# Kernel optimization log

Measured on AMD Instinct MI355X. Metric: run time of the kernel, lower is better.

## Reference

```python
import math
import jax
import jax.numpy as jnp
from jax import lax
import numpy as np

D_MODEL = 1024
BATCH = 2
SEQ = 8192
DEPTH = 2

N_META = 16
BLOCK = 128
META_PAD = BLOCK - N_META
ROPE_THETA = 10000.0
LN_EPS = 1e-5
NEG = -1e30

DA_HEADS = 4
DA_DIM = 64
WB_HEADS = 8
WB_KV = 2
WB_DIM = 64
WINDOW = 128
MC_HEADS = 4
MC_QK = 128
MC_V = 128
CONV_W = 3
N_BRANCH = 3
BRANCH_W = 512
N_GROUPS = 4
EXP_PER_GROUP = 8
N_EXPERTS = N_GROUPS * EXP_PER_GROUP
TOP_K = 2
D_EXPERT = 512

A_Q = DA_HEADS * 2 * DA_DIM
A_K = DA_HEADS * 2 * DA_DIM
A_V = DA_HEADS * 2 * DA_DIM
B_Q = WB_HEADS * WB_DIM
B_K = WB_KV * WB_DIM
B_V = WB_KV * WB_DIM
C_Q = MC_HEADS * MC_QK
C_K = MC_HEADS * MC_QK
C_V = MC_HEADS * MC_V
C_O = MC_HEADS * MC_V
C_G = 4 * MC_HEADS
GATE_W = N_BRANCH * D_MODEL
SPLITS = (A_Q, A_K, A_V, B_Q, B_K, B_V, C_Q, C_K, C_V, C_O, C_G, GATE_W)
D_IN = sum(SPLITS)


F32 = jnp.float32


def layer_norm(x, g, b):
    x32 = x.astype(F32)
    mu = x32.mean(-1, keepdims=True)
    var = jnp.square(x32 - mu).mean(-1, keepdims=True)
    return ((x32 - mu) * lax.rsqrt(var + LN_EPS) * g.astype(F32) + b.astype(F32)).astype(x.dtype)


def rope_tables(length, dim):
    pos = jnp.arange(length, dtype=F32)
    inv = 1.0 / (ROPE_THETA ** (jnp.arange(0, dim, 2, dtype=F32) / dim))
    ang = pos[:, None] * inv[None, :]
    return jnp.cos(ang), jnp.sin(ang)


def apply_rope(x, cos, sin):
    shape = (cos.shape[0],) + (1,) * (x.ndim - 3) + (cos.shape[1],)
    c = cos.reshape(shape).astype(x.dtype)
    s = sin.reshape(shape).astype(x.dtype)
    x1, x2 = jnp.split(x, 2, axis=-1)
    return jnp.concatenate([x1 * c - x2 * s, x2 * c + x1 * s], axis=-1)


def pad_front(x, n, value=0.0):
    return jnp.pad(x, [(0, 0), (n, 0)] + [(0, 0)] * (x.ndim - 2), constant_values=value)


def diff_attention(q, k, v, lam, lam_init, norm_g):
    bsz, length = q.shape[:2]
    qp = pad_front(q, META_PAD)
    nb = qp.shape[1] // BLOCK
    qb = qp.reshape(bsz, nb, BLOCK, DA_HEADS, 2, DA_DIM).transpose(1, 0, 2, 3, 4, 5)
    scale = DA_DIM ** -0.5

    def one_block(qblk):
        s = jnp.einsum('bqhcd,bkhcd->bhcqk', qblk, k).astype(F32) * scale
        p = jax.nn.softmax(s, axis=-1)
        a = p[:, :, 0] - lam * p[:, :, 1]
        return jnp.einsum('bhqk,bkhe->bqhe', a.astype(v.dtype), v)

    o = lax.map(one_block, qb)
    o = o.transpose(1, 0, 2, 3, 4).reshape(bsz, nb * BLOCK, DA_HEADS, 2 * DA_DIM)[:, META_PAD:]
    o32 = o.astype(F32)
    o32 = o32 * lax.rsqrt(jnp.mean(jnp.square(o32), -1, keepdims=True) + LN_EPS) * norm_g.astype(F32) * (1.0 - lam_init)
    return o32.astype(v.dtype).reshape(bsz, length, A_V)


def windowed_gqa(q, k, v, sink):
    bsz, length = q.shape[:2]
    lp = length + META_PAD
    nb = lp // BLOCK
    grp = WB_HEADS // WB_KV
    qb = pad_front(q, META_PAD).reshape(bsz, nb, BLOCK, WB_KV, grp, WB_DIM)
    k_meta, v_meta = k[:, :N_META], v[:, :N_META]

    def band(t):
        tp = jnp.pad(t, [(0, 0), (META_PAD + BLOCK, BLOCK), (0, 0), (0, 0)])
        tp = tp.reshape(bsz, nb + 2, BLOCK, WB_KV, WB_DIM)
        return jnp.concatenate([tp[:, :-2], tp[:, 1:-1], tp[:, 2:]], axis=2)

    kb, vb = band(k), band(v)
    scale = WB_DIM ** -0.5
    s_band = jnp.einsum('bnqkgd,bnskd->bnkgqs', qb, kb).astype(F32) * scale
    s_meta = jnp.einsum('bnqkgd,bmkd->bnkgqm', qb, k_meta).astype(F32) * scale
    qidx = jnp.arange(nb)[:, None] * BLOCK + jnp.arange(BLOCK)[None, :]
    kidx = (jnp.arange(nb)[:, None] - 1) * BLOCK + jnp.arange(3 * BLOCK)[None, :]
    valid = ((kidx[:, None, :] >= BLOCK) & (kidx[:, None, :] < lp)
             & (jnp.abs(qidx[:, :, None] - kidx[:, None, :]) <= WINDOW))
    s_band = jnp.where(valid[None, :, None, None], s_band, NEG)
    s_sink = jnp.broadcast_to(sink.astype(F32).reshape(1, 1, WB_KV, grp, 1, 1), s_meta.shape[:-1] + (1,))
    p = jax.nn.softmax(jnp.concatenate([s_band, s_meta, s_sink], axis=-1), axis=-1)
    p_band = p[..., :3 * BLOCK].astype(v.dtype)
    p_meta = p[..., 3 * BLOCK:3 * BLOCK + N_META].astype(v.dtype)
    o = (jnp.einsum('bnkgqs,bnskd->bnqkgd', p_band, vb)
         + jnp.einsum('bnkgqm,bmkd->bnqkgd', p_meta, v_meta))
    return o.reshape(bsz, lp, B_Q)[:, META_PAD:]


def mlstm_direction(q, k, v, li, lf):
    bsz, lp, heads, dk = q.shape
    dv = v.shape[-1]
    nch = lp // BLOCK

    def chunks(t):
        return jnp.moveaxis(t.reshape((bsz, nch, BLOCK, heads) + t.shape[3:]), 3, 1)

    qc, kc, vc, lic, lfc = chunks(q), chunks(k), chunks(v), chunks(li), chunks(lf)
    b = jnp.cumsum(lfc, axis=-1)
    g = b[..., -1]
    a = g[..., None] - b + lic
    tril = jnp.tril(jnp.ones((BLOCK, BLOCK), dtype=bool))
    dmat = jnp.where(tril, b[..., :, None] - b[..., None, :] + lic[..., None, :], NEG)

    def step(carry, inp):
        c_st, n_st, m_st = carry
        k_i, v_i, a_i, g_i = inp
        m_new = jnp.maximum(g_i + m_st, a_i.max(-1))
        decay = jnp.exp(g_i + m_st - m_new)
        w = jnp.exp(a_i - m_new[..., None])
        c_new = decay[..., None, None] * c_st + jnp.einsum('bhc,bhcd,bhce->bhde', w, k_i, v_i)
        n_new = decay[..., None] * n_st + jnp.einsum('bhc,bhcd->bhd', w, k_i)
        return (c_new, n_new, m_new), (c_st, n_st, m_st)

    init = (jnp.zeros((bsz, heads, dk, dv), F32), jnp.zeros((bsz, heads, dk), F32), jnp.zeros((bsz, heads), F32))
    xs = (jnp.moveaxis(kc, 2, 0), jnp.moveaxis(vc, 2, 0), jnp.moveaxis(a, 2, 0), jnp.moveaxis(g, 2, 0))
    _, (c_prev, n_prev, m_prev) = lax.scan(step, init, xs)
    c_prev = jnp.moveaxis(c_prev, 0, 2)
    n_prev = jnp.moveaxis(n_prev, 0, 2)
    m_prev = jnp.moveaxis(m_prev, 0, 2)
    inter_log = b + m_prev[..., None]
    m_t = jnp.maximum(inter_log, dmat.max(-1))
    inter = jnp.exp(inter_log - m_t)
    s = jnp.einsum('bhncd,bhnsd->bhncs', qc, kc) * jnp.exp(dmat - m_t[..., None])
    num = inter[..., None] * jnp.einsum('bhncd,bhnde->bhnce', qc, c_prev) + jnp.einsum('bhncs,bhnse->bhnce', s, vc)
    den = inter * jnp.einsum('bhncd,bhnd->bhnc', qc, n_prev) + s.sum(-1)
    h = num / jnp.maximum(jnp.abs(den), jnp.exp(-m_t))[..., None]
    return jnp.moveaxis(h, 1, 3).reshape(bsz, lp, heads, dv)


def mlstm_mixer(cq, ck, cv, co, cg, conv_w, conv_b, gate_b, norm_g):
    bsz, length, _ = cq.shape
    qk = jnp.concatenate([cq, ck], axis=-1)
    qk = lax.conv_general_dilated(qk, conv_w[:, None, :].astype(qk.dtype), (1,), [(CONV_W // 2, CONV_W // 2)],
                                  dimension_numbers=('NWC', 'WIO', 'NWC'), feature_group_count=C_Q + C_K)
    qk = jax.nn.silu(qk + conv_b.astype(qk.dtype)).astype(F32)
    q = qk[..., :C_Q].reshape(bsz, length, MC_HEADS, MC_QK)
    k = qk[..., C_Q:].reshape(bsz, length, MC_HEADS, MC_QK) * (MC_QK ** -0.5)
    v = cv.astype(F32).reshape(bsz, length, MC_HEADS, MC_V)
    gates = (cg.astype(F32) + gate_b.astype(F32)).reshape(bsz, length, 4, MC_HEADS)
    li_f = gates[:, :, 0]
    lf_f = jax.nn.log_sigmoid(gates[:, :, 1])
    li_b = gates[:, :, 2]
    lf_b = jax.nn.log_sigmoid(gates[:, :, 3])
    qp, kp, vp = pad_front(q, META_PAD), pad_front(k, META_PAD), pad_front(v, META_PAD)
    h_f = mlstm_direction(qp, kp, vp, pad_front(li_f, META_PAD, NEG), pad_front(lf_f, META_PAD))

    def flip(t):
        return jnp.flip(t, axis=1)

    h_b = flip(mlstm_direction(flip(qp), flip(kp), flip(vp),
                               flip(pad_front(li_b, META_PAD, NEG)), flip(pad_front(lf_b, META_PAD))))
    h = h_f[:, META_PAD:] + h_b[:, META_PAD:]
    mu = h.mean(-1, keepdims=True)
    var = jnp.square(h - mu).mean(-1, keepdims=True)
    hn = (h - mu) * lax.rsqrt(var + LN_EPS) * norm_g.astype(F32).reshape(MC_HEADS, MC_V)
    return (hn.reshape(bsz, length, C_V) * jax.nn.sigmoid(co.astype(F32))).astype(cq.dtype)


def token_mixer(h, cos, sin, lam_init, w_in, conv_w, conv_b, gate_b, lam_q1, lam_k1, lam_q2, lam_k2,
                diff_g, sink, mlstm_g, w_branch, w_out):
    bsz, length, _ = h.shape
    z = h @ w_in
    cuts = np.cumsum(SPLITS)[:-1].tolist()
    aq, ak, av, bq, bk, bv, cq, ck, cv, co, cg, gz = jnp.split(z, cuts, axis=-1)
    qa = apply_rope(aq.reshape(bsz, length, DA_HEADS, 2, DA_DIM), cos, sin)
    ka = apply_rope(ak.reshape(bsz, length, DA_HEADS, 2, DA_DIM), cos, sin)
    va = av.reshape(bsz, length, DA_HEADS, 2 * DA_DIM)
    lam = (jnp.exp(jnp.sum(lam_q1.astype(F32) * lam_k1.astype(F32)))
           - jnp.exp(jnp.sum(lam_q2.astype(F32) * lam_k2.astype(F32))) + lam_init)
    out_a = diff_attention(qa, ka, va, lam, lam_init, diff_g)
    qb = apply_rope(bq.reshape(bsz, length, WB_HEADS, WB_DIM), cos, sin)
    kb = apply_rope(bk.reshape(bsz, length, WB_KV, WB_DIM), cos, sin)
    vb = bv.reshape(bsz, length, WB_KV, WB_DIM)
    out_b = windowed_gqa(qb, kb, vb, sink)
    out_c = mlstm_mixer(cq, ck, cv, co, cg, conv_w, conv_b, gate_b, mlstm_g)
    gates = jax.nn.sigmoid(gz.reshape(bsz, length, N_BRANCH, D_MODEL))
    merged = (gates[:, :, 0] * (out_a @ w_branch[0])
              + gates[:, :, 1] * (out_b @ w_branch[1])
              + gates[:, :, 2] * (out_c @ w_branch[2]))
    return merged @ w_out


def hier_moe(h, w_rg, b_rg, w_re, b_re, w_gate, w_up, w_down):
    bsz, length, dm = h.shape
    n_tok = bsz * length
    xf = h.reshape(n_tok, dm)
    g_logits = (xf @ w_rg).astype(F32) + b_rg.astype(F32)
    g_prob = jax.nn.softmax(g_logits, axis=-1)
    g_sel = jnp.argmax(g_logits, axis=-1)
    p_grp = jnp.max(g_prob, axis=-1)
    e_logits = ((xf @ w_re).astype(F32) + b_re.astype(F32)).reshape(n_tok, N_GROUPS, EXP_PER_GROUP)
    e_logits = e_logits[jnp.arange(n_tok), g_sel]
    top_v, top_i = lax.top_k(e_logits, TOP_K)
    w_tok = jax.nn.softmax(top_v, axis=-1) * p_grp[:, None]
    expert = g_sel[:, None].astype(jnp.int32) * EXP_PER_GROUP + top_i.astype(jnp.int32)
    n_assign = n_tok * TOP_K
    n_blocks = -(-(n_assign + N_EXPERTS * (BLOCK - 1)) // BLOCK)
# ... rest of the reference not shown
```

## Files before the change

### kernel.hip

```cpp
#include <hip/hip_runtime.h>
#include <stdint.h>

#define DI __device__ __forceinline__
typedef unsigned short bf16_t;
typedef __attribute__((ext_vector_type(8))) short bf16x8;
typedef __attribute__((ext_vector_type(16))) float f32x16;
typedef __attribute__((ext_vector_type(2))) float f32x2;
typedef __attribute__((ext_vector_type(4))) float f32x4;
typedef __attribute__((ext_vector_type(4))) unsigned u32x4;
typedef __attribute__((ext_vector_type(2))) unsigned u32x2;
typedef __attribute__((ext_vector_type(2))) __bf16 bf16x2v;
#define MFMA32(a, b, c) __builtin_amdgcn_mfma_f32_32x32x16_bf16((a), (b), (c), 0, 0, 0)

constexpr int NB = 2, SEQ = 8192, NMETA = 16, L = 8208, T = NB * L, TP = 16512, D = 1024;
constexpr int DIN = 7440, DINP = 7680;
constexpr int LPAD = 8320, NCH = 65, MPAD = 112, LK = 8256;
constexpr int NEXP = 32, CAP = 2 * T, HROWS = 2 * T + NEXP * 256;
constexpr int NT = 256;
constexpr int CSTR = 64;
constexpr float LN_EPS = 1e-5f;
constexpr float NEGF = -1e30f;
constexpr int SMEM_TQ = 65536 + 4096 + 64;
constexpr float ALPHA = 1.41421356237309515f;
constexpr float QSCALE = 0.125f * 1.44269504088896341f;
// ... 167 lines not shown
  const int nig = 8 * nN, gid = wgid / nig, fm = gid * 8, gsz = (nM - fm) < 8 ? (nM - fm) : 8;
  pm = fm + ((wgid % nig) % gsz); pn = (wgid % nig) / gsz; return true;
}
}

DI int ropep(int x) { const int d = x & 63; return (x & ~63) + 8 * ((d & 31) >> 2) + 4 * (d >> 5) + (d & 3); }
DI int wmap(int mode, int n) {
  if (mode == 1) {
    if (n < 512) return ropep(n);
    if (n < 1024) return 512 + ropep(n - 512);
    if (n < 1536) return 6400 + (n - 1024);
    if (n < 2048) return 1024 + ropep(n - 1536);
    if (n < 2176) return 1536 + ropep(n - 2048);
    if (n < 2304) return 6400 + 512 + (n - 2176);
    if (n < 2816) return 1664 + (n - 2304);
    if (n < 3328) return 2176 + (n - 2816);
    if (n < 3840) return 6400 + 640 + (n - 3328);
    if (n < 4352) return 2688 + (n - 3840);
    if (n < 4368) return 6272 + (n - 4352);
    return 3200 + (n - 4368);
  }
  if (mode == 2) return 8 * (n >> 2) + (n & 3);
  if (mode == 3) return 8 * (n >> 2) + 4 + (n & 3);
  return n;
}
struct CvJob { const float* src; bf16_t* dst; int K, N, mode, tk, tn; };
DI void cv_load(const CvJob& j, int tid, f32x4 (&v)[4]) {
  const int kk = tid >> 4, c4 = tid & 15, n = j.tn * 64 + 4 * c4;
  _Pragma("unroll") for (int i = 0; i < 4; ++i) {
    v[i] = mk4(0.f, 0.f, 0.f, 0.f);
    if (n < j.N) v[i] = *(const f32x4*)(j.src + (size_t)(j.tk * 64 + kk + 16 * i) * j.N + n);
  }
}
DI void cv_finish(const CvJob& j, int tid, const f32x4 (&v)[4], char* smem) {
  bf16_t* sT = (bf16_t*)smem;
  const int kk = tid >> 4, c4 = tid & 15;
  __syncthreads();
  _Pragma("unroll") for (int i = 0; i < 4; ++i) {
    const int k = kk + 16 * i;
    sT[(4 * c4 + 0) * 72 + k] = f2bf(v[i].x); sT[(4 * c4 + 1) * 72 + k] = f2bf(v[i].y);
    sT[(4 * c4 + 2) * 72 + k] = f2bf(v[i].z); sT[(4 * c4 + 3) * 72 + k] = f2bf(v[i].w);
  }
  __syncthreads();
  const int nn = tid >> 2, kc = tid & 3;
  const int ng = j.tn * 64 + nn;
  if (ng < j.N) {
    const u32x4 v0 = *(const u32x4*)(sT + nn * 72 + 16 * kc);
    const u32x4 v1 = *(const u32x4*)(sT + nn * 72 + 16 * kc + 8);
    bf16_t* d = j.dst + (size_t)wmap(j.mode, ng) * j.K + j.tk * 64 + 16 * kc;
    *(u32x4*)d = v0; *(u32x4*)(d + 8) = v1;
  }
}

constexpr int WS_TILES_IN = 16 * 117, WS_TILES_BR = 3 * 8 * 16, WS_TILES_OUT = 16 * 16;
constexpr int WS_TILES = WS_TILES_IN + WS_TILES_BR + WS_TILES_OUT;
DI CvJob ws_job(const Params& P, int l, int it) {
  CvJob j;
  if (it < WS_TILES_IN) { j.src = P.w_in + (size_t)l * D * DIN; j.K = D; j.N = DIN; j.dst = P.w_in_t; j.mode = 1; j.tk = it / 117; j.tn = it % 117; }
  else if (it < WS_TILES_IN + WS_TILES_BR) {
    const int q = it - WS_TILES_IN, i = q / 128, r = q % 128;
    j.src = P.w_branch + ((size_t)l * 3 + i) * 512 * 1024; j.K = 512; j.N = 1024; j.dst = P.w_br_t + (size_t)i * 1024 * 512; j.mode = 0; j.tk = r / 16; j.tn = r % 16;
  } else {
    const int q = it - WS_TILES_IN - WS_TILES_BR;
    j.src = P.w_out + (size_t)l * D * D; j.K = D; j.N = D; j.dst = P.w_out_t; j.mode = 0; j.tk = q / 16; j.tn = q % 16;
  }
  return j;
}
DI void phase_wconv_small(const Params& P, int l, char* smem, int bid, int nblk) {
  const int tid = otid();
  if (bid >= WS_TILES) return;
  CvJob j = ws_job(P, l, bid); f32x4 v[4];
  cv_load(j, tid, v);
  for (int it = bid; it < WS_TILES; it += nblk) {
    CvJob jn = j; f32x4 vn[4];
    _Pragma("unroll") for (int i = 0; i < 4; ++i) vn[i] = v[i];
    if (it + nblk < WS_TILES) { jn = ws_job(P, l, it + nblk); cv_load(jn, tid, vn); }
    cv_finish(j, tid, v, smem);
    j = jn;
    _Pragma("unroll") for (int i = 0; i < 4; ++i) v[i] = vn[i];
  }
}
constexpr int WE_TILES = NEXP * 384;
DI CvJob we_job(const Params& P, int l, int it) {
  const int e = it / 384, q = it % 384, which = q / 128, r = q % 128;
  const size_t eo = (size_t)l * NEXP + e;
  CvJob j;
  if (which == 0) { j.src = P.w_gate + eo * 1024 * 512; j.K = 1024; j.N = 512; j.dst = P.w_gu_t + (size_t)e * 1024 * 1024; j.mode = 2; j.tk = r / 8; j.tn = r % 8; }
  else if (which == 1) { j.src = P.w_up + eo * 1024 * 512; j.K = 1024; j.N = 512; j.dst = P.w_gu_t + (size_t)e * 1024 * 1024; j.mode = 3; j.tk = r / 8; j.tn = r % 8; }
  else { j.src = P.w_down + eo * 512 * 1024; j.K = 512; j.N = 1024; j.dst = P.w_dn_t + (size_t)e * 1024 * 512; j.mode = 0; j.tk = r / 16; j.tn = r % 16; }
  return j;
}
DI void phase_wconv_experts(const Params& P, int l, char* smem, int half, volatile __attribute__((address_space(3))) int* wgslot) {
  unsigned* ctr = P.ctl + (l * 8 + 6) * 16;
  const int tid = otid();
  for (;;) {
    __syncthreads();
    if (rtid() == 0) wgslot[0] = (int)__hip_atomic_fetch_add(ctr, 2u, __ATOMIC_RELAXED, __HIP_MEMORY_SCOPE_AGENT);
    __syncthreads();
    const int c0 = (wgslot[0] + half) * 8;
    if (c0 >= WE_TILES) break;
    CvJob j = we_job(P, l, c0); f32x4 v[4];
    cv_load(j, tid, v);
    for (int it = c0; it < c0 + 8; ++it) {
      CvJob jn = j; f32x4 vn[4];
      _Pragma("unroll") for (int i = 0; i < 4; ++i) vn[i] = v[i];
      if (it + 1 < c0 + 8) { jn = we_job(P, l, it + 1); cv_load(jn, tid, vn); }
      cv_finish(j, tid, v, smem);
      j = jn;
      _Pragma("unroll") for (int i = 0; i < 4; ++i) v[i] = vn[i];
    }
  }
}

DI void ln16(f32x4 (&v)[4], const float* g, const float* b, int lane) {
  float s = 0.f;
  _Pragma("unroll") for (int i = 0; i < 4; ++i) s += v[i].x + v[i].y + v[i].z + v[i].w;
  const float mu = wave_sum(s) * (1.f / 1024.f);
  float q = 0.f;
  _Pragma("unroll") for (int i = 0; i < 4; ++i) { v[i].x -= mu; v[i].y -= mu; v[i].z -= mu; v[i].w -= mu; q += v[i].x * v[i].x + v[i].y * v[i].y + v[i].z * v[i].z + v[i].w * v[i].w; }
  const float rs = rsqrtf(wave_sum(q) * (1.f / 1024.f) + LN_EPS);
  _Pragma("unroll") for (int i = 0; i < 4; ++i) {
    const f32x4 gg = ((const f32x4*)g)[lane + 64 * i], bb = ((const f32x4*)b)[lane + 64 * i];
    v[i].x = v[i].x * rs * gg.x + bb.x; v[i].y = v[i].y * rs * gg.y + bb.y; v[i].z = v[i].z * rs * gg.z + bb.z; v[i].w = v[i].w * rs * gg.w + bb.w;
  }
}
DI void store_row(const f32x4 (&v)[4], float* hf, bf16_t* hbf, int lane) {
  _Pragma("unroll") for (int i = 0; i < 4; ++i) {
    if (hf) ((f32x4*)hf)[lane + 64 * i] = v[i];
    if (hbf) { u32x2 u; u.x = pk2(v[i].x, v[i].y); u.y = pk2(v[i].z, v[i].w); ((u32x2*)hbf)[lane + 64 * i] = u; }
  }
}

DI void phase_prologue(const Params& P, int bid, int nblk) {
  const int tid = otid(), gtid = bid * NT + tid, gn = nblk * NT;
  for (int i = gtid; i < L * 32; i += gn) {
    const int pos = i >> 5, f = i & 31;
    const float e = (float)(2 * f) / 64.0f;
    const float pw = (float)pow(10000.0, (double)e);
    const float inv = 1.0f / pw;
    const float ang = (float)pos * inv;
    P.cs[i] = mk2((float)cos((double)ang), (float)sin((double)ang));
  }
  if (gtid < 2) {
    const int l = gtid;
    float s1 = 0.f, s2 = 0.f;
    for (int i = 0; i < 64; ++i) { s1 += P.lam_q1[l * 64 + i] * P.lam_k1[l * 64 + i]; s2 += P.lam_q2[l * 64 + i] * P.lam_k2[l * 64 + i]; }
    const float li = (float)(0.8 - 0.6 * exp(-0.3 * (double)l));
    P.lam[l] = expf(s1) - expf(s2) + li;
    P.lam[2 + l] = (float)(1.0 - (0.8 - 0.6 * exp(-0.3 * (double)l)));
  }
  const int lane = tid & 63, wv = (bid * NT + tid) >> 6, nwv = (nblk * NT) >> 6;
  for (int t = wv; t < T; t += nwv) {
    const int b = t >= L ? 1 : 0, pos = t - b * L;
    const float* src = pos < NMETA ? P.meta + (size_t)pos * D : P.x + ((size_t)b * SEQ + (pos - NMETA)) * D;
    f32x4 v[4];
    _Pragma("unroll") for (int i = 0; i < 4; ++i) v[i] = ((const f32x4*)src)[lane + 64 * i];
    ln16(v, P.ln_in_g, P.ln_in_b, lane);
    store_row(v, P.h + (size_t)t * D, P.hb + (size_t)t * D, lane);
  }
}
DI void phase_zero_pads(const Params& P, int bid, int nblk) {
  const int gtid = bid * NT + otid(), gn = nblk * NT;
  for (int i = gtid; i < 8 * 128 * (LK - L); i += gn) { const int r = i / (LK - L), cidx = i % (LK - L); P.vaT[(size_t)r * LK + L + cidx] = 0; }
  for (int i = gtid; i < 4 * 64 * (LK - L); i += gn) { const int r = i / (LK - L), cidx = i % (LK - L); P.vbT[(size_t)r * LK + L + cidx] = 0; }
  for (int i = gtid; i < 8 * 128 * MPAD; i += gn) { const int r = i / MPAD, cidx = i % MPAD; P.cvT[(size_t)r * LPAD + cidx] = 0; }
  for (int i = gtid; i < 8 * MPAD * 128; i += gn) { const int bh = i / (MPAD * 128), r = i % (MPAD * 128); P.qc[(size_t)bh * LPAD * 128 + r] = 0; P.kc[(size_t)bh * LPAD * 128 + r] = 0; }
  if (gtid < NEXP) P.counts[gtid * CSTR] = 0;
}

#define WT_FENCE() asm volatile("s_waitcnt lgkmcnt(0)" ::: "memory")
DI float logsigmoidf_(float x) { return fminf(x, 0.f) - log1pf(__expf(-fabsf(x))); }
DI void phase_mprep(const Params& P, int l, char* smem, int bid, int nblk) {
  const int tid = otid();
  float* sli = (float*)smem;
  float* slf = sli + 256;
  float* sb = slf + 256;
  float* sw = sb + 256;
  float* sred = sw + 256;
  float* sst = sred + 16 * 256;
  for (int it = bid; it < 8 * NCH; it += nblk) {
    const int bh = it < 8 * (NCH - 1) ? it / (NCH - 1) : it - 8 * (NCH - 1), n = it < 8 * (NCH - 1) ? 1 + it % (NCH - 1) : 0, b = bh >> 2, hh = bh & 3;
    __syncthreads();
    if (tid < 128) {
      const int p = 128 * n + tid, pos = p - MPAD;
      float lif = NEGF, lff = 0.f, lib = NEGF, lfb = 0.f;
      if (pos >= 0) {
        const float* g = P.cg + (size_t)(b * L + pos) * 16;
        const float* gb = P.gate_b + l * 16;
        lif = g[0 + hh] + gb[0 + hh]; lff = logsigmoidf_(g[4 + hh] + gb[4 + hh]);
        lib = g[8 + hh] + gb[8 + hh]; lfb = logsigmoidf_(g[12 + hh] + gb[12 + hh]);
      }
      sli[tid] = lif; sli[128 + tid] = lib; slf[tid] = lff; slf[128 + tid] = lfb;
    }
// ... 155 lines not shown
        f32x4 n0[SB], n1[SB]; float gg[SB], aa[SB];
        _Pragma("unroll") for (int k = 0; k < SB; ++k) {
          const int n = dir == 0 ? sb + k : NCH - 1 - sb - k;
          const size_t item = (size_t)seq * NCH + n;
          const float* np = P.nvec + item * 128 + e * 8;
          n0[k] = *(const f32x4*)np; n1[k] = *(const f32x4*)(np + 4);
          gg[k] = P.mstat[item * 4]; aa[k] = P.mstat[item * 4 + 1];
        }
        _Pragma("unroll") for (int k = 0; k < SB; ++k) {
          const int n = dir == 0 ? sb + k : NCH - 1 - sb - k;
          const size_t item = (size_t)seq * NCH + n;
          const float mn = fmaxf(gg[k] + m, aa[k]);
          const float decay = __expf(gg[k] + m - mn), f = __expf(aa[k] - mn);
          float* np = P.nvec + item * 128 + e * 8;
          *(f32x4*)np = mk4(nst[0], nst[1], nst[2], nst[3]); *(f32x4*)(np + 4) = mk4(nst[4], nst[5], nst[6], nst[7]);
          nst[0] = decay * nst[0] + f * n0[k].x; nst[1] = decay * nst[1] + f * n0[k].y; nst[2] = decay * nst[2] + f * n0[k].z; nst[3] = decay * nst[3] + f * n0[k].w;
          nst[4] = decay * nst[4] + f * n1[k].x; nst[5] = decay * nst[5] + f * n1[k].y; nst[6] = decay * nst[6] + f * n1[k].z; nst[7] = decay * nst[7] + f * n1[k].w;
          if (e == 0) P.mstat[item * 4 + 2] = m;
          m = mn;
        }
      }
    }
  }
}
DI void mout_item(const Params& P, int l, int it, char* smem) {
  const int tid = otid(), lane = tid & 63, w = tid >> 6, lr = lane & 31, lh = lane >> 5;
  const int bh = it / NCH, n = it % NCH, b = bh >> 2, hh = bh & 3;
  char* sK = smem;
  char* sV = smem + 32768;
  float* sb = (float*)(smem + 65536);
  float* sc = sb + 256;
  float* spm = sc + 256;
  float* snp = spm + 256;
  __syncthreads();
  {
    const int rin = lane >> 4, cpos = lane & 15;
    _Pragma("unroll") for (int i = 0; i < 16; ++i) {
      const int dir = i >> 3, R = (i & 7) * 4 + w, row = 4 * R + rin;
      const char* src = (const char*)(P.U + ((size_t)(dir * 8 + bh) * NCH + n) * 16384) + (size_t)row * 512 + (cpos ^ (row & 15)) * 32;
      __builtin_amdgcn_global_load_lds((const unsigned*)src, (lds_u32*)(smem + dir * 32768 + R * 1024), 16, 0, 0);
    }
  }
  {
    const int dir = tid >> 7, tau = tid & 127;
    const size_t base = ((size_t)dir * 8 + bh) * LPAD + 128 * n + tau;
    const float bb = P.bcum[base], li = P.ligate[base];
    sb[tid] = bb; sc[tid] = li - bb;
    snp[tid] = P.nvec[((size_t)(dir * 8 + bh) * NCH + n) * 128 + tau];
  }
  __syncthreads();
  if (w < 2) {
    const int i0 = w == 0 ? 2 * lane : 127 - 2 * lane, i1 = w == 0 ? 2 * lane + 1 : 126 - 2 * lane;
    const float e0 = sc[w * 128 + i0], e1 = sc[w * 128 + i1];
    const float p1 = fmaxf(e0, e1);
    float scan = p1;
    _Pragma("unroll") for (int d = 1; d < 64; d <<= 1) { const float tt = shfl_up_f(scan, d, lane); if (lane >= d) scan = fmaxf(scan, tt); }
    float excl = shfl_up_f(scan, 1, lane); if (lane == 0) excl = -3.0e38f;
    spm[w * 128 + i0] = fmaxf(excl, e0); spm[w * 128 + i1] = fmaxf(excl, p1);
  }
  __syncthreads();
  const int t = 32 * w + lr, p = 128 * n + t;
  bf16x8 qf[8];
  _Pragma("unroll") for (int ks = 0; ks < 8; ++ks) qf[ks] = ldfrag(P.qc + ((size_t)bh * LPAD + p) * 128 + 16 * ks + 8 * lh);
  f32x16 acc[2][4];
  float btv[2], mtv[2], den0[2];
  _Pragma("unroll") for (int dir = 0; dir < 2; ++dir) {
    const size_t item = (size_t)(dir * 8 + bh) * NCH + n;
// ... 266 lines not shown
        }
        float mx = s[0];
        _Pragma("unroll") for (int r = 1; r < 16; ++r) mx = fmaxf(mx, s[r]);
        if (__any(mx > DA_THR)) {
          asm volatile("; rare: move the softmax reference" ::: "memory");
          const float dlt = fmaxf(xmax32(mx), 0.f);
          const float al = fexp2(-dlt);
          m[c] += dlt; ls[c] *= al;
          _Pragma("unroll") for (int d = 0; d < 4; ++d) _Pragma("unroll") for (int r = 0; r < 16; ++r) O[c][d][r] *= al;
          _Pragma("unroll") for (int r = 0; r < 16; ++r) s[r] -= dlt;
        }
        float rsum = 0.f;
        _Pragma("unroll") for (int r = 0; r < 16; ++r) { const float pv = fexp2(s[r]); s[r] = pv; rsum += pv; }
        ls[c] += rsum;
        pf[c][0] = packfrag(s, 0); pf[c][1] = packfrag(s, 1);
      }
      _Pragma("unroll") for (int d = 0; d < 4; ++d) {
        const int vrow = 32 * d + lr;
        const char* vp = st + 16384 + vrow * 128;
        const bf16x8 v0 = *(const bf16x8*)(vp + (((kb * 4 + lh) ^ swz(vrow)) << 4));
        const bf16x8 v1 = *(const bf16x8*)(vp + (((kb * 4 + 2 + lh) ^ swz(vrow)) << 4));
        _Pragma("unroll") for (int c = 0; c < 2; ++c) { O[c][d] = MFMA32(v0, pf[c][0], O[c][d]); O[c][d] = MFMA32(v1, pf[c][1], O[c][d]); }
      }
    }
  }
#undef DA16_ISSUE
  _Pragma("unroll") for (int c = 0; c < 2; ++c) ls[c] = xsum32(ls[c]);
  dattn_finish(P, l, bh, q0, O, ls, lr, lh);
}
DI void dattn_combine(const Params& P, int l, int bh, char* smem) {
  const int tid = otid(), lane = tid & 63, w = tid >> 6, lr = lane & 31, lh = lane >> 5;
  f32x16 O[2][4];
  float m[2], ls[2];
  __syncthreads();
  for (int k = 0; k < 16; ++k) {
    const float* pb = (const float*)P.merged + (size_t)(bh + 8 * (w * 16 + k)) * DA_PART + lane;
    _Pragma("unroll") for (int c = 0; c < 2; ++c) {
      const float mb = pb[8192 + c * 64], lb = pb[8192 + 128 + c * 64];
      float fa, fb;
      if (k == 0) { m[c] = mb; ls[c] = lb; fa = 0.f; fb = 1.f; }
      else { const float M = fmaxf(m[c], mb); fa = fexp2(m[c] - M); fb = fexp2(mb - M); ls[c] = ls[c] * fa + lb * fb; m[c] = M; }
      _Pragma("unroll") for (int d = 0; d < 4; ++d) {
        const float* pp = pb + (c * 4 + d) * 1024;
        asm volatile("" : "+v"(pp));
        _Pragma("unroll") for (int r = 0; r < 16; ++r) {
          const float ov = pp[r * 64];
          O[c][d][r] = k == 0 ? ov : O[c][d][r] * fa + ov * fb;
        }
      }
    }
  }
  dattn_merge4(O, m, ls, smem, lane, w);
  if (w == 0) dattn_finish(P, l, bh, 8192, O, ls, lr, lh);
}

DI void swa_item(const Params& P, int l, int it, char* smem) {
  const int tid = otid(), lane = tid & 63, w = tid >> 6, lr = lane & 31, lh = lane >> 5;
  const int NQT = (L + 31) / 32;
  const int bk = it / NQT, qt = it % NQT, b = bk >> 1, kv = bk & 1, hq = kv * 4 + w;
  const int q0 = qt * 32;
  const int qi = min(q0 + lr, L - 1);
  bf16x8 qf[4];
  _Pragma("unroll") for (int ks = 0; ks < 4; ++ks) qf[ks] = ldfrag(P.qb + ((size_t)(b * 8 + hq) * L + qi) * 64 + 16 * ks + 8 * lh);
  f32x16 O[2]; O[0] = zero16(); O[1] = zero16();
  float m = P.sink[l * 8 + hq] * 1.44269504088896341f, ls = 1.f;
  const bf16_t* kbase = P.kb + (size_t)(b * 2 + kv) * L * 64;
  const bf16_t* vbase = P.vbT + (size_t)(b * 2 + kv) * 64 * LK;
  const int qpos = q0 + lr;
  char* sK = smem;
  char* sV = smem + 5 * 4096;
  bf16x8 ta[5], tb[5];
#define SWA_LOAD(ph_) _Pragma("unroll") for (int i = 0; i < 5; ++i) { \
    { const int rr_ = 40 * w + 8 * i + (lane >> 3), bb_ = rr_ >> 5, bi_ = 5 * (ph_) + bb_; const int k1_ = bi_ == 0 ? 0 : q0 - 160 + 32 * bi_; \
      const int krow_ = min(max(k1_ + (rr_ & 31), 0), L - 1); ta[i] = ldfrag(kbase + (size_t)krow_ * 64 + (lane & 7) * 8); } \
    { const int j_ = 5 * w + i, bb_ = j_ >> 2, bi_ = 5 * (ph_) + bb_; const int k0_ = bi_ == 0 ? 0 : q0 - 160 + 32 * bi_; const int kc0_ = min(max(k0_, 0), LK - 32); \
      tb[i] = ldfrag(vbase + (size_t)(16 * (j_ & 3) + (lane >> 2)) * LK + kc0_ + (lane & 3) * 8); } }
#define SWA_STORE() _Pragma("unroll") for (int i = 0; i < 5; ++i) { \
    { const int rr_ = 40 * w + 8 * i + (lane >> 3), bb_ = rr_ >> 5, r_ = rr_ & 31; *(bf16x8*)(sK + bb_ * 4096 + r_ * 128 + (((lane & 7) ^ swz(r_)) << 4)) = ta[i]; } \
    { const int j_ = 5 * w + i, bb_ = j_ >> 2, rv_ = 16 * (j_ & 3) + (lane >> 2); *(bf16x8*)(sV + bb_ * 4096 + rv_ * 64 + (((lane & 3) ^ ((rv_ >> 2) & 3)) << 4)) = tb[i]; } }
  SWA_LOAD(0)
  __syncthreads();
  SWA_STORE()
  __syncthreads();
  SWA_LOAD(1)
  __builtin_amdgcn_sched_barrier(0);
  _Pragma("unroll") for (int ph = 0; ph < 2; ++ph) {
    if (ph == 1) { __syncthreads(); SWA_STORE() __syncthreads(); }
    _Pragma("unroll") for (int bb = 0; bb < 5; ++bb) {
      const int bi = 5 * ph + bb;
      const int k0 = bi == 0 ? 0 : q0 - 160 + 32 * bi;
      f32x16 s = zero16();
      {
        const int krow = kswap(lr);
        _Pragma("unroll") for (int ks = 0; ks < 4; ++ks) s = MFMA32(*(const bf16x8*)(sK + bb * 4096 + krow * 128 + (((2 * ks + lh) ^ swz(krow)) << 4)), qf[ks], s);
      }
      float mx = -3.0e38f;
      _Pragma("unroll") for (int r = 0; r < 16; ++r) {
        const int kj = k0 + keyoff(r, lh);
        bool ok;
        if (bi == 0) ok = kj < NMETA;
        else ok = kj >= NMETA && kj < L && kj >= qpos - 128 && kj <= qpos + 128;
        const float v = ok ? s[r] : -3.0e38f;
        s[r] = v; mx = fmaxf(mx, v);
      }
      mx = xmax32(mx);
      const float mn = fmaxf(m, mx);
      const float al = fexp2(m - mn);
      float rsum = 0.f;
      _Pragma("unroll") for (int r = 0; r < 16; ++r) { const float pv = fexp2(s[r] - mn); s[r] = pv; rsum += pv; }
      rsum = xsum32(rsum);
      ls = ls * al + rsum; m = mn;
      _Pragma("unroll") for (int d = 0; d < 2; ++d) _Pragma("unroll") for (int r = 0; r < 16; ++r) O[d][r] *= al;
      const bf16x8 p0 = packfrag(s, 0), p1 = packfrag(s, 1);
      _Pragma("unroll") for (int d = 0; d < 2; ++d) {
        const int vrow = 32 * d + lr;
        const char* vp = sV + bb * 4096 + vrow * 64;
        const int sx = (vrow >> 2) & 3;
        O[d] = MFMA32(*(const bf16x8*)(vp + ((lh ^ sx) << 4)), p0, O[d]);
        O[d] = MFMA32(*(const bf16x8*)(vp + (((2 + lh) ^ sx) << 4)), p1, O[d]);
      }
    }
  }
#undef SWA_LOAD
#undef SWA_STORE
  if (qpos < L) {
    const float inv = 1.f / ls;
    const size_t tok = (size_t)b * L + qpos;
    _Pragma("unroll") for (int d = 0; d < 2; ++d) _Pragma("unroll") for (int rg = 0; rg < 4; ++rg) {
      const int dv = 32 * d + 8 * rg + 4 * lh;
      u32x2 ou;
      ou.x = pk2(O[d][4 * rg + 0] * inv, O[d][4 * rg + 1] * inv);
      ou.y = pk2(O[d][4 * rg + 2] * inv, O[d][4 * rg + 3] * inv);
      *(u32x2*)(P.ob + tok * 512 + hq * 64 + dv) = ou;
    }
  }
}
// ... 109 lines not shown
      _Pragma("unroll") for (int m = 0; m < 4; ++m) _Pragma("unroll") for (int bj = 0; bj < 2; ++bj) _Pragma("unroll") for (int n = 0; n < 2; ++n)
        hv[m][bj][n] = *(const g8::f32x4*)(h0 + (size_t)(128 * ai + 16 * m) * D + 128 * bj + 16 * n);
      __builtin_amdgcn_sched_barrier(0);
      _Pragma("unroll") for (int m = 0; m < 4; ++m) _Pragma("unroll") for (int bj = 0; bj < 2; ++bj) _Pragma("unroll") for (int n = 0; n < 2; ++n)
        *(g8::f32x4*)(h0 + (size_t)(128 * ai + 16 * m) * D + 128 * bj + 16 * n) = ALPHA * hv[m][bj][n] + acc[ai][bj][m][n];
      __builtin_amdgcn_sched_barrier(0);
    }
  }
};
DI void phase_p3b(const Params& P, int l, char* smem, char* smem_wg, int bid, int nblk) {
  if ((bid >> 1) < 32) p3b_tail(P, smem_wg, bid >> 1);
  {
    SchedP3b S; S.A = (const char*)P.merged; S.B = (const char*)P.w_out_t; S.G = nblk >> 1; S.c = bid >> 1;
    EpiP3b E; E.h = P.h;
    g8::gemm_phase(( g8::lds_u8*)smem_wg, D, S, E);
  }
}

typedef __attribute__((ext_vector_type(4))) float f32x4v;
DI void phase_router_prep(const Params& P, int bid, int nblk) {
  const int gtid = bid * NT + otid(), gn = nblk * NT;
  for (int i = gtid; i < 2 * 64 * 3 * 64 * 4; i += gn) {
    const int sidx = i & 3, lane = (i >> 2) & 63, n = (i >> 8) % 3, chunk = ((i >> 8) / 3) & 63, l = (i >> 8) / 192;
    const int c = 16 * chunk + 4 * (lane >> 4) + sidx, j = lane & 15;
    float wv = 0.f;
    if (n < 2) wv = P.w_re[((size_t)l * D + c) * 32 + 16 * n + j];
    else if (j < 4) wv = P.w_rg[((size_t)l * D + c) * 4 + j];
    P.rwp[i] = wv * P.ln1_g[l * D + c];
  }
  const int wv_ = gtid >> 6, lane = gtid & 63;
  if (wv_ < 2 * 36) {
    const int l = wv_ / 36, o = wv_ % 36;
    float sg = 0.f, sb = 0.f;
    for (int c = lane; c < D; c += 64) {
      const float wv = o < 32 ? P.w_re[((size_t)l * D + c) * 32 + o] : P.w_rg[((size_t)l * D + c) * 4 + o - 32];
      sg += P.ln1_g[l * D + c] * wv; sb += P.ln1_b[l * D + c] * wv;
    }
    sg = wave_sum(sg); sb = wave_sum(sb);
    if (lane == 0) { P.rgb[(l * 2 + 0) * 48 + o] = sg; P.rgb[(l * 2 + 1) * 48 + o] = sb + (o < 32 ? P.b_re[l * 32 + o] : P.b_rg[l * 4 + o - 32]); }
  }
}
DI void phase_p4(const Params& P, int l, char* smem, int bid, int nblk) {
  const int tid = otid(), lane = tid & 63, w = tid >> 6, wv = (bid * NT + tid) >> 6, nwv = (nblk * NT) >> 6;
  float* raw = (float*)smem + w * 768;
  const f32x4* wp = (const f32x4*)P.rwp + (size_t)l * 64 * 3 * 64 + lane;
  const int nrb = min(nblk, (T / 16 + 3) / 4), nwr = nrb * 4;
  for (int wt = bid < nrb ? bid * 4 + w : T / 16; wt < T / 16; wt += nwr) {
    const int t0 = wt * 16;
    f32x4v acc[3];
    _Pragma("unroll") for (int n = 0; n < 3; ++n) { acc[n][0] = 0.f; acc[n][1] = 0.f; acc[n][2] = 0.f; acc[n][3] = 0.f; }
    const float* xa = P.h + (size_t)(t0 + (lane & 15)) * D + 4 * (lane >> 4);
    f32x4 A0[4], B0[4][3], A1[4], B1[4][3];
    float s1 = 0.f, s2 = 0.f;
#define P4_LOAD(Ab, Bb, c0) _Pragma("unroll") for (int u = 0; u < 4; ++u) { Ab[u] = *(const f32x4*)(xa + 16 * ((c0) + u)); \
      _Pragma("unroll") for (int n = 0; n < 3; ++n) Bb[u][n] = wp[(((c0) + u) * 3 + n) * 64]; }
#define P4_MMA(Ab, Bb) _Pragma("unroll") for (int u = 0; u < 4; ++u) { const f32x4 a = Ab[u]; \
      s1 += (a.x + a.y) + (a.z + a.w); s2 += (a.x * a.x + a.y * a.y) + (a.z * a.z + a.w * a.w); \
      _Pragma("unroll") for (int n = 0; n < 3; ++n) acc[n] = __builtin_amdgcn_mfma_f32_16x16x4f32(a.x, Bb[u][n].x, acc[n], 0, 0, 0); \
      _Pragma("unroll") for (int n = 0; n < 3; ++n) acc[n] = __builtin_amdgcn_mfma_f32_16x16x4f32(a.y, Bb[u][n].y, acc[n], 0, 0, 0); \
      _Pragma("unroll") for (int n = 0; n < 3; ++n) acc[n] = __builtin_amdgcn_mfma_f32_16x16x4f32(a.z, Bb[u][n].z, acc[n], 0, 0, 0); \
      _Pragma("unroll") for (int n = 0; n < 3; ++n) acc[n] = __builtin_amdgcn_mfma_f32_16x16x4f32(a.w, Bb[u][n].w, acc[n], 0, 0, 0); }
    P4_LOAD(A0, B0, 0)
    _Pragma("unroll 1") for (int ch = 0; ch < 64; ch += 8) {
      P4_LOAD(A1, B1, ch + 4)
      __builtin_amdgcn_sched_barrier(0);
      P4_MMA(A0, B0)
      __builtin_amdgcn_sched_barrier(0);
// ... 29 lines not shown
        store_row(v[j], P.h + (size_t)(t0 + q0 + j) * D, P.hb + (size_t)(t0 + q0 + j) * D, lane);
      }
    }
    WT_FENCE();
    if (lane < 16) {
      const int t = t0 + lane;
      const float mu = raw[640 + 2 * lane], rs = raw[640 + 2 * lane + 1];
      const float* G = P.rgb + (l * 2) * 48; const float* Bc = G + 48;
      float gl[4];
      _Pragma("unroll") for (int g = 0; g < 4; ++g) gl[g] = rs * (raw[lane * 40 + 32 + g] - mu * G[32 + g]) + Bc[32 + g];
      int gs = 0; float gm = gl[0];
      for (int g = 1; g < 4; ++g) if (gl[g] > gm) { gm = gl[g]; gs = g; }
      float den = 0.f;
      _Pragma("unroll") for (int g = 0; g < 4; ++g) den += expf(gl[g] - gm);
      const float pg = 1.f / den;
      float el[8];
      _Pragma("unroll") for (int e = 0; e < 8; ++e) el[e] = rs * (raw[lane * 40 + gs * 8 + e] - mu * G[gs * 8 + e]) + Bc[gs * 8 + e];
      int i1 = 0; float v1 = el[0];
      for (int e = 1; e < 8; ++e) if (el[e] > v1) { v1 = el[e]; i1 = e; }
      int i2 = -1; float v2 = -3.0e38f;
      _Pragma("unroll") for (int e = 0; e < 8; ++e) if (e != i1 && el[e] > v2) { v2 = el[e]; i2 = e; }
      if (i2 < 0) i2 = (i1 + 1) & 7;
      const float ex = expf(v2 - v1);
      const float w1 = pg / (1.f + ex), w2 = pg * ex / (1.f + ex);
      const int e1 = gs * 8 + i1, e2 = gs * 8 + i2;
      const int r1 = atomicAdd(P.counts + e1 * CSTR, 1), r2 = atomicAdd(P.counts + e2 * CSTR, 1);
      P.tok_slot[2 * t] = e1 * CAP + r1; P.tok_slot[2 * t + 1] = e2 * CAP + r2;
      P.tok_w[2 * t] = w1; P.tok_w[2 * t + 1] = w2;
      P.slot_tok[(size_t)e1 * CAP + r1] = t; P.slot_tok[(size_t)e2 * CAP + r2] = t;
    }
  }
}

DI bool moe_unit(const int* counts, int i, int G, int c, int& e, int& mi, int& pn, int& cnt, int& hs) {
  int tot = 0;
  for (int x = 0; x < NEXP; ++x) tot += (counts[x * CSTR] + 255) >> 8;
  const int U = tot * 4, g = i * G + c;
  if (g >= U) return false;
  const int q = U / 8, r = U % 8, xcd = g % 8, off = g / 8;
  const int idx = (xcd < r ? xcd * (q + 1) : r * (q + 1) + (xcd - r) * q) + off;
  const int mt = idx >> 2; pn = idx & 3;
  int acc = 0; e = 0; mi = 0; cnt = 0; hs = 0;
  for (int x = 0; x < NEXP; ++x) {
    const int cx = counts[x * CSTR], n = (cx + 255) >> 8;
    if (mt < acc + n) { e = x; mi = mt - acc; cnt = cx; hs = acc * 256; return true; }
    acc += n;
  }
  return false;
}
constexpr int MOE_TAB = 131072 + 512, MOE_MAXU = 8;
DI void moe_table(const int* counts, int G, int c, char* smem_wg) {
  const int tid = rtid();
  __syncthreads();
  if (tid < MOE_MAXU) {
    int e = 0, mi = 0, pn = 0, cnt = 0, hs = 0;
    const bool ok = moe_unit(counts, tid, G, c, e, mi, pn, cnt, hs);
    int* tb = (int*)(smem_wg + MOE_TAB) + tid * 8;
    tb[0] = ok ? 1 : 0; tb[1] = e; tb[2] = mi; tb[3] = pn; tb[4] = cnt; tb[5] = hs;
  }
  __syncthreads();
}
DI bool moe_next(int i, int& e, int& mi, int& pn, int& cnt, int& hs) {
  if (i >= MOE_MAXU) return false;
  const LAS_I* tb = (const LAS_I*)(size_t)(MOE_TAB + i * 32);
  const int ok = __builtin_amdgcn_readfirstlane(tb[0]);
  e = __builtin_amdgcn_readfirstlane(tb[1]); mi = __builtin_amdgcn_readfirstlane(tb[2]); pn = __builtin_amdgcn_readfirstlane(tb[3]);
  cnt = __builtin_amdgcn_readfirstlane(tb[4]); hs = __builtin_amdgcn_readfirstlane(tb[5]);
  return ok != 0;
}
struct SchedP5a {
  static constexpr bool GATHER = true;
  const int* counts; const int* slot_tok; const char* hb; const char* w; int G, c;
  DI bool next(int i, g8::Unit& u) const {
    int e, mi, pn, cnt, hs;
    if (!moe_next(i, e, mi, pn, cnt, hs)) return false;
    u.pm = hs + mi * 256; u.pn = pn; u.tag = e; u.x0 = e * CAP + mi * 256; u.x1 = cnt - mi * 256;
    u.a = hb; u.b = w + ((size_t)e * 1024 + (size_t)pn * 256) * D * 2; return true;
  }
  DI void arows(const g8::Unit& u, int R0, unsigned (&pk)[2]) const {
    const int* st = slot_tok + u.x0; const int lim = u.x1 - 1;
    const int t0 = st[min(R0, lim)], t1 = st[min(R0 + 64, lim)], t2 = st[min(R0 + 128, lim)], t3 = st[min(R0 + 192, lim)];
    pk[0] = (unsigned)t0 | ((unsigned)t1 << 16); pk[1] = (unsigned)t2 | ((unsigned)t3 << 16);
  }
};
struct EpiP5a {
  static constexpr bool PERM = true;
  bf16_t* H;
  DI bool keep(const g8::Unit&) const { return false; }
  DI void operator()(g8::f32x4 (&acc)[2][2][4][2], const g8::Unit& u, int wr, int wc, int fr, int fq) const {
// ... 379 lines not shown
```

Measured before the change: 2.656 ms.

## Double-buffer weight-conversion smem, trim barriers, cheapen masks and prologue math

Several small independent tweaks. Weight-conversion tiles alternate between two shared-memory buffers so a leading barrier can be dropped, and expert conversion uses finer-grained chunks near the end for load balance. The prologue uses single-precision trig and interleaves table and row work by block parity, the sliding-window attention skips per-element masking for interior key blocks, some barriers are removed, and MoE scheduling caches expert counts in shared memory. The removed barriers and the assumed buffer-size headroom could cause races if an earlier phase still uses the same shared memory, and single-precision trig slightly changes the rotary tables.

```diff
diff --git a/kernel.hip b/kernel.hip
--- a/kernel.hip
+++ b/kernel.hip
@@ -223,10 +223,9 @@
     if (n < j.N) v[i] = *(const f32x4*)(j.src + (size_t)(j.tk * 64 + kk + 16 * i) * j.N + n);
   }
 }
-DI void cv_finish(const CvJob& j, int tid, const f32x4 (&v)[4], char* smem) {
-  bf16_t* sT = (bf16_t*)smem;
+DI void cv_finish(const CvJob& j, int tid, const f32x4 (&v)[4], char* smem, int par) {
+  bf16_t* sT = (bf16_t*)(smem + par * 9216);
   const int kk = tid >> 4, c4 = tid & 15;
-  __syncthreads();
   _Pragma("unroll") for (int i = 0; i < 4; ++i) {
     const int k = kk + 16 * i;
     sT[(4 * c4 + 0) * 72 + k] = f2bf(v[i].x); sT[(4 * c4 + 1) * 72 + k] = f2bf(v[i].y);
@@ -262,11 +261,13 @@
   if (bid >= WS_TILES) return;
   CvJob j = ws_job(P, l, bid); f32x4 v[4];
   cv_load(j, tid, v);
+  int par = 0;
+  __syncthreads();
   for (int it = bid; it < WS_TILES; it += nblk) {
     CvJob jn = j; f32x4 vn[4];
     _Pragma("unroll") for (int i = 0; i < 4; ++i) vn[i] = v[i];
     if (it + nblk < WS_TILES) { jn = ws_job(P, l, it + nblk); cv_load(jn, tid, vn); }
-    cv_finish(j, tid, v, smem);
+    cv_finish(j, tid, v, smem, par); par ^= 1;
     j = jn;
     _Pragma("unroll") for (int i = 0; i < 4; ++i) v[i] = vn[i];
   }
@@ -288,15 +289,17 @@
     __syncthreads();
     if (rtid() == 0) wgslot[0] = (int)__hip_atomic_fetch_add(ctr, 2u, __ATOMIC_RELAXED, __HIP_MEMORY_SCOPE_AGENT);
     __syncthreads();
-    const int c0 = (wgslot[0] + half) * 8;
+    constexpr int WE_BIG = (WE_TILES * 3 / 4) / 8;
+    const int cid = wgslot[0] + half;
+    const int c0 = cid < WE_BIG ? cid * 8 : WE_BIG * 8 + (cid - WE_BIG) * 2, cn = cid < WE_BIG ? 8 : 2;
     if (c0 >= WE_TILES) break;
     CvJob j = we_job(P, l, c0); f32x4 v[4];
     cv_load(j, tid, v);
-    for (int it = c0; it < c0 + 8; ++it) {
+    for (int it = c0; it < c0 + cn; ++it) {
       CvJob jn = j; f32x4 vn[4];
       _Pragma("unroll") for (int i = 0; i < 4; ++i) vn[i] = v[i];
-      if (it + 1 < c0 + 8) { jn = we_job(P, l, it + 1); cv_load(jn, tid, vn); }
-      cv_finish(j, tid, v, smem);
+      if (it + 1 < c0 + cn) { jn = we_job(P, l, it + 1); cv_load(jn, tid, vn); }
+      cv_finish(j, tid, v, smem, it & 1);
       j = jn;
       _Pragma("unroll") for (int i = 0; i < 4; ++i) v[i] = vn[i];
     }
@@ -322,15 +325,14 @@
   }
 }
 
-DI void phase_prologue(const Params& P, int bid, int nblk) {
+DI void prologue_tables(const Params& P, int bid, int nblk) {
   const int tid = otid(), gtid = bid * NT + tid, gn = nblk * NT;
   for (int i = gtid; i < L * 32; i += gn) {
     const int pos = i >> 5, f = i & 31;
     const float e = (float)(2 * f) / 64.0f;
-    const float pw = (float)pow(10000.0, (double)e);
-    const float inv = 1.0f / pw;
+    const float inv = 1.0f / powf(10000.0f, e);
     const float ang = (float)pos * inv;
-    P.cs[i] = mk2((float)cos((double)ang), (float)sin((double)ang));
+    P.cs[i] = mk2(cosf(ang), sinf(ang));
   }
   if (gtid < 2) {
     const int l = gtid;
@@ -340,6 +342,9 @@
     P.lam[l] = expf(s1) - expf(s2) + li;
     P.lam[2 + l] = (float)(1.0 - (0.8 - 0.6 * exp(-0.3 * (double)l)));
   }
+}
+DI void prologue_rows(const Params& P, int bid, int nblk) {
+  const int tid = otid();
   const int lane = tid & 63, wv = (bid * NT + tid) >> 6, nwv = (nblk * NT) >> 6;
   for (int t = wv; t < T; t += nwv) {
     const int b = t >= L ? 1 : 0, pos = t - b * L;
@@ -350,6 +355,11 @@
     store_row(v, P.h + (size_t)t * D, P.hb + (size_t)t * D, lane);
   }
 }
+DI void phase_prologue(const Params& P, int bid, int nblk) {
+  if (bid & 1) { prologue_rows(P, bid, nblk); prologue_tables(P, bid, nblk); }
+  else { prologue_tables(P, bid, nblk); prologue_rows(P, bid, nblk); }
+}
+
 DI void phase_zero_pads(const Params& P, int bid, int nblk) {
   const int gtid = bid * NT + otid(), gn = nblk * NT;
   for (int i = gtid; i < 8 * 128 * (LK - L); i += gn) { const int r = i / (LK - L), cidx = i % (LK - L); P.vaT[(size_t)r * LK + L + cidx] = 0; }
@@ -571,7 +581,6 @@
   float* sc = sb + 256;
   float* spm = sc + 256;
   float* snp = spm + 256;
-  __syncthreads();
   {
     const int rin = lane >> 4, cpos = lane & 15;
     _Pragma("unroll") for (int i = 0; i < 16; ++i) {
@@ -904,7 +913,6 @@
   const int tid = otid(), lane = tid & 63, w = tid >> 6, lr = lane & 31, lh = lane >> 5;
   f32x16 O[2][4];
   float m[2], ls[2];
-  __syncthreads();
   for (int k = 0; k < 16; ++k) {
     const float* pb = (const float*)P.merged + (size_t)(bh + 8 * (w * 16 + k)) * DA_PART + lane;
     _Pragma("unroll") for (int c = 0; c < 2; ++c) {
@@ -951,7 +959,6 @@
     { const int rr_ = 40 * w + 8 * i + (lane >> 3), bb_ = rr_ >> 5, r_ = rr_ & 31; *(bf16x8*)(sK + bb_ * 4096 + r_ * 128 + (((lane & 7) ^ swz(r_)) << 4)) = ta[i]; } \
     { const int j_ = 5 * w + i, bb_ = j_ >> 2, rv_ = 16 * (j_ & 3) + (lane >> 2); *(bf16x8*)(sV + bb_ * 4096 + rv_ * 64 + (((lane & 3) ^ ((rv_ >> 2) & 3)) << 4)) = tb[i]; } }
   SWA_LOAD(0)
-  __syncthreads();
   SWA_STORE()
   __syncthreads();
   SWA_LOAD(1)
@@ -967,13 +974,19 @@
         _Pragma("unroll") for (int ks = 0; ks < 4; ++ks) s = MFMA32(*(const bf16x8*)(sK + bb * 4096 + krow * 128 + (((2 * ks + lh) ^ swz(krow)) << 4)), qf[ks], s);
       }
       float mx = -3.0e38f;
-      _Pragma("unroll") for (int r = 0; r < 16; ++r) {
-        const int kj = k0 + keyoff(r, lh);
-        bool ok;
-        if (bi == 0) ok = kj < NMETA;
-        else ok = kj >= NMETA && kj < L && kj >= qpos - 128 && kj <= qpos + 128;
-        const float v = ok ? s[r] : -3.0e38f;
-        s[r] = v; mx = fmaxf(mx, v);
+      if (bi >= 2 && bi <= 8 && k0 >= NMETA && k0 + 32 <= L) {
+        _Pragma("unroll") for (int r = 0; r < 16; ++r) mx = fmaxf(mx, s[r]);
+      } else {
+        _Pragma("unroll") for (int r = 0; r < 16; ++r) {
+          const int kj = k0 + keyoff(r, lh);
+          bool ok;
+          if (bi == 0) ok = kj < NMETA;
+          else if (bi == 1) ok = kj >= NMETA && kj >= qpos - 128;
+          else if (bi == 9) ok = kj < L && kj <= qpos + 128;
+          else ok = kj >= NMETA && kj < L;
+          const float v = ok ? s[r] : -3.0e38f;
+          s[r] = v; mx = fmaxf(mx, v);
+        }
       }
       mx = xmax32(mx);
       const float mn = fmaxf(m, mx);
@@ -1149,7 +1162,7 @@
   if (wv_ < 2 * 36) {
     const int l = wv_ / 36, o = wv_ % 36;
     float sg = 0.f, sb = 0.f;
-    for (int c = lane; c < D; c += 64) {
+    _Pragma("unroll") for (int c = lane; c < D; c += 64) {
       const float wv = o < 32 ? P.w_re[((size_t)l * D + c) * 32 + o] : P.w_rg[((size_t)l * D + c) * 4 + o - 32];
       sg += P.ln1_g[l * D + c] * wv; sb += P.ln1_b[l * D + c] * wv;
     }
@@ -1245,9 +1258,10 @@
   }
 }
 
+template <int STR>
 DI bool moe_unit(const int* counts, int i, int G, int c, int& e, int& mi, int& pn, int& cnt, int& hs) {
   int tot = 0;
-  for (int x = 0; x < NEXP; ++x) tot += (counts[x * CSTR] + 255) >> 8;
+  for (int x = 0; x < NEXP; ++x) tot += (counts[x * STR] + 255) >> 8;
   const int U = tot * 4, g = i * G + c;
   if (g >= U) return false;
   const int q = U / 8, r = U % 8, xcd = g % 8, off = g / 8;
@@ -1255,7 +1269,7 @@
   const int mt = idx >> 2; pn = idx & 3;
   int acc = 0; e = 0; mi = 0; cnt = 0; hs = 0;
   for (int x = 0; x < NEXP; ++x) {
-    const int cx = counts[x * CSTR], n = (cx + 255) >> 8;
+    const int cx = counts[x * STR], n = (cx + 255) >> 8;
     if (mt < acc + n) { e = x; mi = mt - acc; cnt = cx; hs = acc * 256; return true; }
     acc += n;
   }
@@ -1264,10 +1278,13 @@
 constexpr int MOE_TAB = 131072 + 512, MOE_MAXU = 8;
 DI void moe_table(const int* counts, int G, int c, char* smem_wg) {
   const int tid = rtid();
+  int* cl = (int*)(smem_wg + MOE_TAB + 512);
+  __syncthreads();
+  if (tid < NEXP) cl[tid] = counts[tid * CSTR];
   __syncthreads();
   if (tid < MOE_MAXU) {
     int e = 0, mi = 0, pn = 0, cnt = 0, hs = 0;
-    const bool ok = moe_unit(counts, tid, G, c, e, mi, pn, cnt, hs);
+    const bool ok = moe_unit<1>(cl, tid, G, c, e, mi, pn, cnt, hs);
     int* tb = (int*)(smem_wg + MOE_TAB) + tid * 8;
     tb[0] = ok ? 1 : 0; tb[1] = e; tb[2] = mi; tb[3] = pn; tb[4] = cnt; tb[5] = hs;
   }
```

After: 2.642 ms. No clear change (-0.5%).
